# Optimization experiments

Hardware: AMD Instinct MI355X
Metric: run time of the kernel (lower is better)

Reference implementation:

```python
"""Hybrid bidirectional encoder trunk: 2 layers of parallel head groups
(short gated convolution mixer + bidirectional multi-scale retention in chunkwise
recurrent form) sharing one combined input projection and one output projection,
followed by a gated ConvFFN channel mixer; pre-RMSNorm, plain residuals, final RMSNorm.

Inputs:  x (BATCH, SEQ, D_MODEL) float32, positions (BATCH, SEQ) int32, parameters.
Output:  (BATCH, SEQ, D_MODEL).
"""
import jax, jax.numpy as jnp
from jax import lax
import numpy as np

D_MODEL = 4096
BATCH = 4
SEQ = 4096
DEPTH = 2

MIX_WIDTH = D_MODEL
CONV_WIDTH = MIX_WIDTH // 2
CONV_GROUPS = 16
RET_WIDTH = MIX_WIDTH - CONV_WIDTH
RET_HEADS = 8
RET_HEAD_DIM = RET_WIDTH // RET_HEADS
CHUNK = 128
SHORT_CONV = 3
D_FF = 256 * ((8 * D_MODEL // 3 + 255) // 256)
ROPE_BASE = 10000.0
EPS = 1e-6
IN_COLS = 3 * CONV_WIDTH + 4 * RET_WIDTH


def rmsnorm(x, g):
    xf = x.astype(jnp.float32)
    y = xf * lax.rsqrt(jnp.mean(xf * xf, axis=-1, keepdims=True) + EPS)
    return (y * g.astype(jnp.float32)).astype(x.dtype)


def dwconv3(x, w, b):
    xp = jnp.pad(x, ((0, 0), (1, 1), (0, 0)))
    return xp[:, :-2] * w[0] + xp[:, 1:-1] * w[1] + xp[:, 2:] * w[2] + b


def rotary(t, cos, sin):
    t1, t2 = jnp.split(t, 2, axis=-1)
    return jnp.concatenate([t1 * cos - t2 * sin, t2 * cos + t1 * sin], axis=-1)


def bidir_retention(q, k, v, log_gamma):
    """Chunkwise-recurrent bidirectional retention.
    o_n = sum_{m<=n} gf^(n-m) q_n.k_m v_m + sum_{m>n} gb^(m-n) q_n.k_m v_m
    q,k,v (B,S,H,D); log_gamma (2,H) float32 (forward, backward). Returns (B,S,H,D)."""
    b, s, h, d = q.shape
    n = s // CHUNK

    def chunks(t):
        return t.reshape(b, n, CHUNK, h, d).transpose(0, 3, 1, 2, 4)

    q, k, v = chunks(q), chunks(k), chunks(v)
    lf = log_gamma[0][:, None]
    lb = log_gamma[1][:, None]
    pos = jnp.arange(CHUNK, dtype=jnp.float32)
    rel = pos[:, None] - pos[None, :]
    dec = jnp.where(rel >= 0,
                    jnp.exp(lf[:, :, None] * jnp.maximum(rel, 0.0)),
                    jnp.exp(lb[:, :, None] * jnp.maximum(-rel, 0.0)))
    scores = jnp.einsum('bhnid,bhnjd->bhnij', q, k) * dec[None, :, None]
    o = jnp.einsum('bhnij,bhnje->bhnie', scores, v)
    wk_f = jnp.exp(lf * (CHUNK - 1 - pos))
    wk_b = jnp.exp(lb * pos)
    kv_f = jnp.einsum('bhncd,bhnce->bhnde', k * wk_f[None, :, None, :, None], v)
    kv_b = jnp.einsum('bhncd,bhnce->bhnde', k * wk_b[None, :, None, :, None], v)
    g_chunk_f = jnp.exp(lf * CHUNK)[None, :, :, None]
    g_chunk_b = jnp.exp(lb * CHUNK)[None, :, :, None]

    def step_f(state, kv):
        return state * g_chunk_f + kv, state

    def step_b(state, kv):
        return state * g_chunk_b + kv, state

    zeros = jnp.zeros(kv_f.shape[:2] + kv_f.shape[3:], kv_f.dtype)
    _, state_f = lax.scan(step_f, zeros, jnp.moveaxis(kv_f, 2, 0))
    _, state_b = lax.scan(step_b, zeros, jnp.moveaxis(kv_b, 2, 0), reverse=True)
    state_f = jnp.moveaxis(state_f, 0, 2)
    state_b = jnp.moveaxis(state_b, 0, 2)
    wq_f = jnp.exp(lf * (pos + 1.0))[None, :, None, :, None]
    wq_b = jnp.exp(lb * (CHUNK - pos))[None, :, None, :, None]
    o = o + wq_f * jnp.einsum('bhnid,bhnde->bhnie', q, state_f) \
          + wq_b * jnp.einsum('bhnid,bhnde->bhnie', q, state_b)
    return o.transpose(0, 2, 3, 1, 4).reshape(b, s, h, d)


def setup_inputs(seed: int = 0) -> dict:
    key = jax.random.key(seed)
    ks = jax.random.split(key, 18)
    f32 = jnp.float32
    nrm = lambda k, shape, scale: jax.random.normal(k, shape, f32) * scale
    base_logit = jnp.asarray(np.log(2.0 ** (5 + np.arange(RET_HEADS)) - 1.0), f32)
    return {
        "x": nrm(ks[0], (BATCH, SEQ, D_MODEL), 1.0),
        "positions": jnp.broadcast_to(jnp.arange(SEQ, dtype=jnp.int32), (BATCH, SEQ)),
        "norm1_g": 1.0 + nrm(ks[1], (DEPTH, D_MODEL), 0.02),
        "w_in": nrm(ks[2], (DEPTH, D_MODEL, IN_COLS), D_MODEL ** -0.5),
        "conv_a_w": nrm(ks[3], (DEPTH, SHORT_CONV, CONV_WIDTH), SHORT_CONV ** -0.5),
        "conv_a_b": nrm(ks[4], (DEPTH, CONV_WIDTH), 0.02),
        "beta_a": 1.0 + nrm(ks[5], (DEPTH, CONV_WIDTH), 0.02),
        "ret_decay_logit": base_logit + nrm(ks[6], (DEPTH, 2, RET_HEADS), 0.05),
        "ret_gn_g": 1.0 + nrm(ks[7], (DEPTH, RET_WIDTH), 0.02),
        "w_out": nrm(ks[8], (DEPTH, MIX_WIDTH, D_MODEL), MIX_WIDTH ** -0.5),
        "norm2_g": 1.0 + nrm(ks[9], (DEPTH, D_MODEL), 0.02),
        "w_gate": nrm(ks[10], (DEPTH, D_MODEL, D_FF), D_MODEL ** -0.5),
        "w_up": nrm(ks[11], (DEPTH, D_MODEL, D_FF), D_MODEL ** -0.5),
        "ffn_conv_w": nrm(ks[12], (DEPTH, SHORT_CONV, D_FF), SHORT_CONV ** -0.5),
        "ffn_conv_b": nrm(ks[13], (DEPTH, D_FF), 0.02),
        "w_down": nrm(ks[14], (DEPTH, D_FF, D_MODEL), D_FF ** -0.5),
        "norm_f_g": 1.0 + nrm(ks[15], (D_MODEL,), 0.02),
    }


def reference(x, positions, norm1_g, w_in, conv_a_w, conv_a_b, beta_a, ret_decay_logit,
              ret_gn_g, w_out, norm2_g, w_gate, w_up, ffn_conv_w, ffn_conv_b, w_down,
              norm_f_g):
    b, s, _ = x.shape
    half = RET_HEAD_DIM // 2
    inv_freq = ROPE_BASE ** (-jnp.arange(half, dtype=jnp.float32) / half)
    ang = positions.astype(jnp.float32)[..., None] * inv_freq
    cos = jnp.cos(ang)[:, :, None, :].astype(x.dtype)
    sin = jnp.sin(ang)[:, :, None, :].astype(x.dtype)
    split_pts = [CONV_WIDTH, 2 * CONV_WIDTH, 3 * CONV_WIDTH,
                 3 * CONV_WIDTH + RET_WIDTH, 3 * CONV_WIDTH + 2 * RET_WIDTH,
                 3 * CONV_WIDTH + 3 * RET_WIDTH]

    for l in range(DEPTH):
        h = rmsnorm(x, norm1_g[l])
        proj = h @ w_in[l]
        a_b, a_c, a_x, r_q, r_k, r_v, r_g = jnp.split(proj, split_pts, axis=-1)
        ya = a_b * dwconv3(a_c * a_x, conv_a_w[l], conv_a_b[l])
        ya = rmsnorm(ya.reshape(b, s, CONV_GROUPS, CONV_WIDTH // CONV_GROUPS),
                     jnp.ones((), jnp.float32)).reshape(b, s, CONV_WIDTH) * beta_a[l]
        q = rotary(r_q.reshape(b, s, RET_HEADS, RET_HEAD_DIM), cos, sin) * (RET_HEAD_DIM ** -0.5)
        k = rotary(r_k.reshape(b, s, RET_HEADS, RET_HEAD_DIM), cos, sin)
        v = r_v.reshape(b, s, RET_HEADS, RET_HEAD_DIM)
        log_gamma = jax.nn.log_sigmoid(ret_decay_logit[l].astype(jnp.float32))
        o = bidir_retention(q, k, v, log_gamma).astype(jnp.float32)
        mu = jnp.mean(o, axis=-1, keepdims=True)
        var = jnp.mean(jnp.square(o - mu), axis=-1, keepdims=True)
        o = ((o - mu) * lax.rsqrt(var + EPS)).reshape(b, s, RET_WIDTH) * ret_gn_g[l]
        yr = o.astype(x.dtype) * jax.nn.silu(r_g)
        y = jnp.concatenate([ya.astype(x.dtype), yr], axis=-1) @ w_out[l]
        x = x + y
        h = rmsnorm(x, norm2_g[l])
        gate = dwconv3(h @ w_gate[l], ffn_conv_w[l], ffn_conv_b[l])
        x = x + (jax.nn.silu(gate) * (h @ w_up[l])) @ w_down[l]

    return rmsnorm(x, norm_f_g)
```

## Files before the change

### kernel.hip

```cpp
#include <hip/hip_runtime.h>
#include <cstdio>
#include <cstdint>

#ifndef PH_MASK
#define PH_MASK 0x3ff
#endif
#define PHON(k) ((PH_MASK >> (k)) & 1)
#ifndef PH_REPEAT
#define PH_REPEAT 0
#endif
#define PHREP(k) (((PH_REPEAT >> (k)) & 1) ? 2 : 1)
#ifndef MK_SPLIT
#define MK_SPLIT 0
#endif

namespace pg8 {
#define PG8_LAS __attribute__((address_space(3)))
typedef unsigned short bf16_t;
typedef short bf16x8 __attribute__((ext_vector_type(8)));
typedef float f32x4 __attribute__((ext_vector_type(4)));
typedef unsigned u32x4 __attribute__((ext_vector_type(4)));
constexpr int BM = 256, BK = 64, HALF = 128, HTB = HALF * BK * 2  , STAGE_BYTES = 8 * HTB, NXCD = 8, WGM = 8;

__host__ __device__ __forceinline__ int lds_byte(int r, int c) { const int st = (r >> 4) * 2 + (c >> 5), rr = r & 15, cc = c & 31, ob = rr * 64 + cc * 2; return st * 1024 + (ob ^ (((ob >> 9) & 1) << 5)); }
// ... 16 lines not shown
    __device__ __forceinline__ void done(const Unit&) const {}
};

#ifndef PROBE_GEMM
#define PROBE_GEMM 0
#endif
struct ProbeOrder : StaticOrder {
    __host__ __device__ bool next(int i, Unit& u) const { const bool ok = StaticOrder::next(i, u); if (PROBE_GEMM == 2) { u.pm = 0; u.pn = 0; } return ok; }
};
__device__ __forceinline__ unsigned cvt_pk_bf16(float lo, float hi) { unsigned r; asm volatile("v_cvt_pk_bf16_f32 %0, %1, %2" : "=v"(r) : "v"(lo), "v"(hi)); return r; }
__device__ __forceinline__ u32x4 pack8(const f32x4 a, const f32x4 b) { u32x4 w; w.x = cvt_pk_bf16(a[0], a[1]); w.y = cvt_pk_bf16(a[2], a[3]); w.z = cvt_pk_bf16(b[0], b[1]); w.w = cvt_pk_bf16(b[2], b[3]); return w; }

struct EpiIn {
    static constexpr bool PERM = true, AFTER_DRAIN = false;
    bf16_t* O; int ldc; const float* rstd; const float* cosb; const float* sinb;
    __device__ __forceinline__ void operator()(const f32x4 (&acc)[2][2][4][2], const Unit& u, int wr, int wc, int fr, int fq) const {
        asm volatile("" : "+v"(fr), "+v"(fq));
        const int row0 = u.pm * BM + wr * 64 + fr, col0 = u.pn * BM + wc * 32 + 8 * fq, typ = u.pn >> 3;
        const bool rot = (typ == 3) || (typ == 5); const float osc = (typ == 3) ? 0.0625f : 1.0f;
#pragma unroll
        for (int ai = 0; ai < 2; ++ai)
#pragma unroll
            for (int m = 0; m < 4; ++m) { const int row = row0 + ai * HALF + m * 16; const float rs = rstd[row]; bf16_t* rowp = O + (size_t)row * ldc + col0;
                if (rot) { const float sc = rs * osc; const float* cp = cosb + (size_t)row * 128 + wc * 32 + 8 * fq; const float* sp = sinb + (size_t)row * 128 + wc * 32 + 8 * fq;
                    const f32x4 c0 = *(const f32x4*)cp, c1 = *(const f32x4*)(cp + 4), s0 = *(const f32x4*)sp, s1 = *(const f32x4*)(sp + 4);
                    const f32x4 a0 = acc[ai][0][m][0] * sc, a1 = acc[ai][0][m][1] * sc, b0 = acc[ai][1][m][0] * sc, b1 = acc[ai][1][m][1] * sc;
                    *(u32x4*)(rowp) = pack8(a0 * c0 - b0 * s0, a1 * c1 - b1 * s1);
                    *(u32x4*)(rowp + HALF) = pack8(b0 * c0 + a0 * s0, b1 * c1 + a1 * s1);
                } else {
#pragma unroll
                    for (int bj = 0; bj < 2; ++bj) *(u32x4*)(rowp + bj * HALF) = pack8(acc[ai][bj][m][0] * rs, acc[ai][bj][m][1] * rs);
                } }
    }
};
struct EpiKV {
    static constexpr bool PERM = true, AFTER_DRAIN = false;
    bf16_t* KFT; bf16_t* KBT; bf16_t* VT; int ldc; const float* rstd; const float* cosT; const float* sinT; const float* lgam;
    __device__ __forceinline__ void operator()(const f32x4 (&acc)[2][2][4][2], const Unit& u, int wr, int wc, int fr, int fq) const {
        asm volatile("" : "+v"(fr), "+v"(fq));
        const int tok0 = u.pn * BM + wc * 32 + 8 * fq;
        if (u.pm < 8) {
            const int h = u.pm; const float lf = lgam[h], lb = lgam[8 + h];
#pragma unroll
            for (int bj = 0; bj < 2; ++bj) { const int tok = tok0 + bj * HALF; const f32x4 r0 = *(const f32x4*)(rstd + tok), r1 = *(const f32x4*)(rstd + tok + 4);
                f32x4 wf0, wf1, wb0, wb1; const int cpos = wc * 32 + 8 * fq;
#pragma unroll
                for (int j = 0; j < 4; ++j) { wf0[j] = __expf(lf * (float)(127 - (cpos + j))); wf1[j] = __expf(lf * (float)(127 - (cpos + 4 + j))); wb0[j] = __expf(lb * (float)(cpos + j)); wb1[j] = __expf(lb * (float)(cpos + 4 + j)); }
#pragma unroll
                for (int m = 0; m < 4; ++m) { const int d = wr * 64 + m * 16 + fr;
                    const float* cp = cosT + (size_t)d * ldc + tok; const float* sp = sinT + (size_t)d * ldc + tok;
                    const f32x4 c0 = *(const f32x4*)cp, c1 = *(const f32x4*)(cp + 4), s0 = *(const f32x4*)sp, s1 = *(const f32x4*)(sp + 4);
                    const f32x4 a0 = acc[0][bj][m][0] * r0, a1 = acc[0][bj][m][1] * r1, b0 = acc[1][bj][m][0] * r0, b1 = acc[1][bj][m][1] * r1;
                    const f32x4 o10 = a0 * c0 - b0 * s0, o11 = a1 * c1 - b1 * s1, o20 = b0 * c0 + a0 * s0, o21 = b1 * c1 + a1 * s1;
                    const size_t off1 = (size_t)(h * 256 + d) * ldc + tok, off2 = off1 + (size_t)128 * ldc;
                    *(u32x4*)(KFT + off1) = pack8(o10 * wf0, o11 * wf1); *(u32x4*)(KFT + off2) = pack8(o20 * wf0, o21 * wf1);
                    *(u32x4*)(KBT + off1) = pack8(o10 * wb0, o11 * wb1); *(u32x4*)(KBT + off2) = pack8(o20 * wb0, o21 * wb1); } }
        } else {
            const int rowb = (u.pm - 8) * BM + wr * 64 + fr;
#pragma unroll
            for (int bj = 0; bj < 2; ++bj) { const int tok = tok0 + bj * HALF; const f32x4 r0 = *(const f32x4*)(rstd + tok), r1 = *(const f32x4*)(rstd + tok + 4);
#pragma unroll
                for (int ai = 0; ai < 2; ++ai)
#pragma unroll
                    for (int m = 0; m < 4; ++m) *(u32x4*)(VT + (size_t)(rowb + ai * HALF + m * 16) * ldc + tok) = pack8(acc[ai][bj][m][0] * r0, acc[ai][bj][m][1] * r1); }
        }
    }
};
struct EpiScale {
    static constexpr bool PERM = true, AFTER_DRAIN = false;
    bf16_t* O; int ldc; const float* rstd;
    __device__ __forceinline__ void operator()(const f32x4 (&acc)[2][2][4][2], const Unit& u, int wr, int wc, int fr, int fq) const {
        asm volatile("" : "+v"(fr), "+v"(fq));
        const int row0 = u.pm * BM + wr * 64 + fr, col0 = u.pn * BM + wc * 32 + 8 * fq;
#pragma unroll
        for (int ai = 0; ai < 2; ++ai)
#pragma unroll
            for (int m = 0; m < 4; ++m) { const int row = row0 + ai * HALF + m * 16; const float rs = rstd[row]; bf16_t* rowp = O + (size_t)row * ldc + col0;
#pragma unroll
                for (int bj = 0; bj < 2; ++bj) *(u32x4*)(rowp + bj * HALF) = pack8(acc[ai][bj][m][0] * rs, acc[ai][bj][m][1] * rs); }
    }
};
struct EpiRes {
    static constexpr bool PERM = true, AFTER_DRAIN = false;
    const float* xin; float* xout; bf16_t* xb; float* part; int ldc;
    __device__ __forceinline__ void operator()(const f32x4 (&acc)[2][2][4][2], const Unit& u, int wr, int wc, int fr, int fq) const {
        asm volatile("" : "+v"(fr), "+v"(fq));
        const int row0 = u.pm * BM + wr * 64 + fr, col0 = u.pn * BM + wc * 32 + 8 * fq;
#pragma unroll
        for (int ai = 0; ai < 2; ++ai)
#pragma unroll
            for (int m = 0; m < 4; ++m) { const int row = row0 + ai * HALF + m * 16; const size_t off = (size_t)row * ldc + col0; float ss = 0.f;
#pragma unroll
                for (int bj = 0; bj < 2; ++bj) { const f32x4 x0 = *(const f32x4*)(xin + off + bj * HALF), x1 = *(const f32x4*)(xin + off + bj * HALF + 4);
                    const f32x4 v0 = x0 + acc[ai][bj][m][0], v1 = x1 + acc[ai][bj][m][1];
                    *(f32x4*)(xout + off + bj * HALF) = v0; *(f32x4*)(xout + off + bj * HALF + 4) = v1; *(u32x4*)(xb + off + bj * HALF) = pack8(v0, v1);
                    ss += (v0[0] * v0[0] + v0[1] * v0[1]) + (v0[2] * v0[2] + v0[3] * v0[3]) + (v1[0] * v1[0] + v1[1] * v1[1]) + (v1[2] * v1[2] + v1[3] * v1[3]); }
                ss += __shfl_xor(ss, 16); ss += __shfl_xor(ss, 32);
                if (fq == 0) part[(size_t)row * 64 + u.pn * 4 + wc] = ss; }
    }
};

template <class Epi, class Sched, bool ALIGN_EPI = false, bool SP2 = false>
__device__ __forceinline__ void gemm_phase(PG8_LAS unsigned char* lds, const Gemm g, const Sched& S, const Epi& E) {
    int tid_ = threadIdx.x; asm volatile("" : "+v"(tid_));
    const int tid = tid_, wid = __builtin_amdgcn_readfirstlane(tid >> 6), lane = tid & 63, wr = wid >> 2, wc = wid & 3, fr = lane & 15, fq = lane >> 4;
    const int K = g.K, nt = K / BK;
    unsigned voffA[2], voffB[2];
#pragma unroll
    for (int i = 0; i < 2; ++i) { int R, C; stage_rc(tid * 16 + i * 8192, R, C); const int Rb = Epi::PERM ? ((R & ~31) + perm32(R & 31)) : R;
        voffA[i] = (unsigned)(R * K + C) * 2u; voffB[i] = (unsigned)(Rb * K + C) * 2u; }
    const size_t kstep = (size_t)(BK * 2);
    const size_t hstep = (size_t)HALF * K * 2;
    const size_t tstep = 2 * hstep;
    const unsigned ldsw = (unsigned)wid * 1024u;
    const int aoff = lds_byte(wr * 64 + fr, fq * 8), boff = lds_byte(wc * 32 + fr, fq * 8);
#define PG8_SA(b, h) (((b) * 2 + (h)) * HTB)
#define PG8_SB(b, h) ((4 + (b) * 2 + (h)) * HTB)
#define PG8_STAGE(bufoff, gbase, voff) do { _Pragma("unroll") for (int _i = 0; _i < 2; ++_i) \
        __builtin_amdgcn_global_load_lds((const unsigned*)((const char*)(gbase) + (voff)[_i]), (PG8_LAS unsigned*)(lds + (bufoff) + ldsw + _i * 8192), 16, 0, 0); } while (0)
#define PG8_LDA(dst, b, h) do { _Pragma("unroll") for (int m = 0; m < 4; ++m) _Pragma("unroll") for (int k = 0; k < 2; ++k) dst[m][k] = *(const PG8_LAS bf16x8*)(lds + PG8_SA(b, h) + aoff + m * 2048 + k * 1024); } while (0)
#define PG8_LDB(dst, b, h) do { _Pragma("unroll") for (int n = 0; n < 2; ++n) _Pragma("unroll") for (int k = 0; k < 2; ++k) dst[n][k] = *(const PG8_LAS bf16x8*)(lds + PG8_SB(b, h) + boff + n * 2048 + k * 1024); } while (0)
#define PG8_MMA(ai, bj, At, Bt) do { __builtin_amdgcn_s_setprio(1); _Pragma("unroll") for (int m = 0; m < 4; ++m) _Pragma("unroll") for (int n = 0; n < 2; ++n) _Pragma("unroll") for (int k = 0; k < 2; ++k) \
        acc[ai][bj][m][n] = __builtin_amdgcn_mfma_f32_16x16x32_bf16(Bt[n][k], At[m][k], acc[ai][bj][m][n], 0, 0, 0); __builtin_amdgcn_s_setprio(0); } while (0)
#define PG8_WAIT_V(n) asm volatile("s_waitcnt vmcnt(" #n ")" ::: "memory")
#define PG8_WAIT_L(n) asm volatile("s_waitcnt lgkmcnt(" #n ")" ::: "memory")
#define PG8_BAR __builtin_amdgcn_s_barrier()
#define PG8_SCHED __builtin_amdgcn_sched_barrier(0)
    Unit cur, nxt; int ui = 0;
    if (!S.next(0, cur)) return;
    f32x4 acc[2][2][4][2];
#pragma unroll
    for (int a = 0; a < 2; ++a)
#pragma unroll
        for (int b = 0; b < 2; ++b)
#pragma unroll
            for (int m = 0; m < 4; ++m)
#pragma unroll
                for (int n = 0; n < 2; ++n) acc[a][b][m][n] = (f32x4){0.f, 0.f, 0.f, 0.f};
    bf16x8 At[4][2], B0[2][2], B1[2][2];
    const char* cA = (const char*)g.A + (size_t)cur.pm * tstep; const char* cB = (const char*)g.Bt + (size_t)cur.pn * tstep;
    S.a_ready(cur);
    if constexpr (SP2) {
        PG8_STAGE(PG8_SB(0, 0), cB, voffB); PG8_STAGE(PG8_SB(0, 1), cB + hstep, voffB); PG8_STAGE(PG8_SA(0, 0), cA, voffA); PG8_STAGE(PG8_SA(0, 1), cA + hstep, voffA);
        if (wr == 1) PG8_BAR;
        PG8_WAIT_V(2); PG8_BAR;
        PG8_STAGE(PG8_SB(1, 0), cB + kstep, voffB); PG8_STAGE(PG8_SA(1, 0), cA + kstep, voffA); PG8_STAGE(PG8_SB(1, 1), cB + hstep + kstep, voffB);
        PG8_WAIT_V(6); PG8_BAR;
    } else {
// ... 296 lines not shown
#pragma unroll
            for (int j = 0; j < 16; ++j) ss += (v[j].x * v[j].x + v[j].y * v[j].y) + (v[j].z * v[j].z + v[j].w * v[j].w);
            ss = wave_sum(ss); if (F.lane == 0) F_rstd1[m] = 1.0f / sqrtf(ss * (1.0f / D) + EPS);
            bf16* o = F_XB + (size_t)m * D + 8 * F.lane;
#pragma unroll
            for (int j = 0; j < 8; ++j) *(v4u*)(o + 512 * j) = pg8::pack8(v[2 * j], v[2 * j + 1]); }
        { const int gt = gw * 64 + F.lane, NT = NGW * 64; const int j = gt & 127;
          const float inv = exp2f(-(float)j * (13.287712379549449f / 128.0f));
          for (int idx = gt; idx < M * 128; idx += NT) { const int m = idx >> 7; const float ang = (float)F_pos[m] * inv;
              const double a = (double)ang, k = rint(a * 0.15915494309189535), r = a - k * 6.283185307179586; const float rf = (float)r;
              const float c = cosf(rf), s = sinf(rf);
              F_cosb[idx] = c; F_sinb[idx] = s; F_cosT[(size_t)j * M + m] = c; F_sinT[(size_t)j * M + m] = s; } }
        if (blockIdx.x == 0 && F.tid < DEPTH * 2 * RH) { const float xl = F_dlogit[F.tid]; const float t = __expf(-xl);
            const float ser = t * (1.0f - t * (0.5f - t * (0.33333334f - t * (0.25f - t * 0.2f)))); F_lgam[F.tid] = -((t < 0.04f) ? ser : __logf(1.0f + t)); }
    } else rstd_from_part(F, F_rstd1);
}

__device__ __forceinline__ void mixer_a(Frame& F, int l) {
    const int gw = F.vcu * NWAVES + F.wave, NGW = F.G * NWAVES;
    for (int item = gw; item < (M / 32) * 4; item += NGW) {
        const int t0 = (item >> 2) * 32, c0 = (item & 3) * 512 + F.lane * 8;
        float w0[8], w1[8], w2[8], bb[8], be[8];
        { const float* cw = F_conv_a_w + (size_t)l * 3 * CW + c0; const float* cb = F_conv_a_b + (size_t)l * CW + c0; const float* bt = F_beta_a + (size_t)l * CW + c0;
#pragma unroll
          for (int j = 0; j < 8; ++j) { w0[j] = cw[j]; w1[j] = cw[CW + j]; w2[j] = cw[2 * CW + j]; bb[j] = cb[j]; be[j] = bt[j]; } }
        float pp[8], pc[8], pn[8];
        auto prod = [&](int t, float (&p)[8]) { const bf16* r = F_PROJ + (size_t)t * N1 + c0; float a[8], b[8]; unpack8(*(const v4u*)(r + COL_AC), a); unpack8(*(const v4u*)(r + COL_AX), b);
#pragma unroll
            for (int j = 0; j < 8; ++j) p[j] = a[j] * b[j]; };
        if ((t0 & (SEQ - 1)) == 0) {
#pragma unroll
            for (int j = 0; j < 8; ++j) pp[j] = 0.f;
        } else prod(t0 - 1, pp);
        prod(t0, pc);
        for (int t = t0; t < t0 + 32; ++t) {
            if ((t & (SEQ - 1)) == SEQ - 1) {
#pragma unroll
                for (int j = 0; j < 8; ++j) pn[j] = 0.f;
            } else prod(t + 1, pn);
            float ab[8], y[8]; unpack8(*(const v4u*)(F_PROJ + (size_t)t * N1 + COL_AB + c0), ab); float ss = 0.f;
#pragma unroll
            for (int j = 0; j < 8; ++j) { y[j] = ab[j] * (w0[j] * pp[j] + w1[j] * pc[j] + w2[j] * pn[j] + bb[j]); ss += y[j] * y[j]; }
            ss += __shfl_xor(ss, 1); ss += __shfl_xor(ss, 2); ss += __shfl_xor(ss, 4); ss += __shfl_xor(ss, 8);
            const float r = 1.0f / sqrtf(ss * (1.0f / 128.0f) + EPS);
            v4u o; o.x = pk2(y[0] * r * be[0], y[1] * r * be[1]); o.y = pk2(y[2] * r * be[2], y[3] * r * be[3]); o.z = pk2(y[4] * r * be[4], y[5] * r * be[5]); o.w = pk2(y[6] * r * be[6], y[7] * r * be[7]);
            *(v4u*)(F_YCAT + (size_t)t * D + c0) = o;
#pragma unroll
            for (int j = 0; j < 8; ++j) { pp[j] = pc[j]; pc[j] = pn[j]; }
        }
    }
}

#define MFMA32(a, b, c) __builtin_amdgcn_mfma_f32_32x32x16_bf16((a), (b), (c), 0, 0, 0)
__device__ __forceinline__ void scan_phase(Frame& F, int l) {
    const int gw = F.vcu * NWAVES + F.wave, NGW = F.G * NWAVES, li = F.lane & 31, hh = F.lane >> 5;
    for (int unit = gw; unit < BATCH * RH * 2 * 8 * 4; unit += NGW) {
        const int eq = unit & 3, dblk = (unit >> 2) & 7, dir = (unit >> 5) & 1, h = (unit >> 6) & 7, b = unit >> 9;
        const bf16* KT = (dir ? F_KBT : F_KFT) + (size_t)(h * HD + dblk * 32 + li) * M + (size_t)b * SEQ + 8 * hh;
        const bf16* VT = F_VT + (size_t)(h * HD + eq * 64 + li) * M + (size_t)b * SEQ + 8 * hh;
        bf16* ST = (dir ? F_SBT : F_SFT) + ((size_t)(b * RH + h) * NCH * HD + eq * 64 + li) * HD + dblk * 32 + 4 * hh;
        const float g128 = __expf(128.0f * F_lgam[l * 16 + dir * 8 + h]);
        f32x16 s0, s1;
#pragma unroll
        for (int r = 0; r < 16; ++r) { s0[r] = 0.f; s1[r] = 0.f; }
        for (int step = 0; step < NCH; ++step) {
            const int n = dir ? (NCH - 1 - step) : step;
            bf16* st = ST + (size_t)n * HD * HD;
#pragma unroll
            for (int g = 0; g < 4; ++g) { v2u a; a.x = pk2(s0[4 * g], s0[4 * g + 1]); a.y = pk2(s0[4 * g + 2], s0[4 * g + 3]); *(v2u*)(st + 8 * g) = a;
                v2u c; c.x = pk2(s1[4 * g], s1[4 * g + 1]); c.y = pk2(s1[4 * g + 2], s1[4 * g + 3]); *(v2u*)(st + 32 * HD + 8 * g) = c; }
#pragma unroll
            for (int r = 0; r < 16; ++r) { s0[r] *= g128; s1[r] *= g128; }
            const bf16* kt = KT + n * CHUNK; const bf16* vt = VT + n * CHUNK;
#pragma unroll
            for (int ks = 0; ks < 8; ++ks) { const bf16x8 a = *(const bf16x8*)(kt + 16 * ks), b0 = *(const bf16x8*)(vt + 16 * ks), b1 = *(const bf16x8*)(vt + (size_t)32 * M + 16 * ks);
                s0 = MFMA32(a, b0, s0); s1 = MFMA32(a, b1, s1); }
        }
    }
}

__device__ __forceinline__ void dma16(const char* g, LAS unsigned char* l) { __builtin_amdgcn_global_load_lds((const unsigned*)g, (LAS unsigned*)l, 16, 0, 0); }
__device__ __forceinline__ void intra_dma(Frame& F, const int kind, const int p, LAS unsigned char* dst, int b, int h, int n, int w, int lane) {
    const int tok0 = b * SEQ + n * CHUNK;
    if (kind == 4) {
        const int r0 = w * 4 + (lane >> 4), c = (lane & 15) ^ (r0 & 15);
        const char* g0 = (const char*)F_VT + ((size_t)(h * HD) * M + tok0) * 2 + c * 16;
#pragma unroll
        for (int q = 0; q < 4; ++q) { const int row = q * 32 + r0, e = 128 * (row >> 6) + 64 * p + (row & 63); dma16(g0 + (size_t)e * M * 2, dst + q * 8192 + w * 1024); }
    } else {
        const int r0 = w * 2 + (lane >> 5), c = (lane & 31) ^ (r0 & 15);
        if (kind == 0 || kind == 1) {
            const char* g0 = (const char*)F_PROJ + ((size_t)(tok0 + (kind == 1 ? 64 * p : 0) + r0) * N1 + (kind == 0 ? COL_Q : COL_K) + h * HD) * 2 + c * 16;
#pragma unroll
            for (int q = 0; q < (kind == 0 ? 8 : 4); ++q) dma16(g0 + (size_t)q * 16 * N1 * 2, dst + q * 8192 + w * 1024);
        } else {
            const char* g0 = (const char*)(kind == 2 ? F_SFT : F_SBT) + ((size_t)(b * RH + h) * NCH + n) * HD * HD * 2 + c * 16;
#pragma unroll
            for (int q = 0; q < 4; ++q) { const int row = q * 16 + r0, e = 128 * (row >> 5) + 32 * p + (row & 31); dma16(g0 + (size_t)e * HD * 2, dst + q * 8192 + w * 1024); }
        }
    }
}
__device__ __forceinline__ void intra_phase(Frame& F, int l) {
    LAS unsigned char* QS = F.lds + RING_OFF; LAS unsigned char* BUF = QS + 65536; LAS float* red1 = (LAS float*)(QS + 131072); LAS float* red2 = red1 + 256;
    const int w = F.wave, ib = w & 3, eh = w >> 2, li = F.lane & 31, hh = F.lane >> 5, sw = li & 15, yx = hh ^ sw;
    const float L2E = 1.4426950408889634f;
    const int nun = BATCH * RH * NCH;
    if (F.vcu < nun) { const int u0 = F.vcu; intra_dma(F, 0, 0, QS, u0 >> 8, (u0 >> 5) & 7, u0 & 31, w, F.lane); intra_dma(F, 1, 0, BUF, u0 >> 8, (u0 >> 5) & 7, u0 & 31, w, F.lane); }
    for (int unit = F.vcu; unit < nun; unit += F.G) {
        const int n = unit & 31, h = (unit >> 5) & 7, b = unit >> 8;
        const int nxt = unit + F.G; const bool has_next = nxt < nun; const int n2 = nxt & 31, h2 = (nxt >> 5) & 7, b2 = nxt >> 8;
        int i = 32 * ib + li; asm volatile("" : "+v"(i));
        const int tok0 = b * SEQ + n * CHUNK, tok = tok0 + i;
        const float lf = F_lgam[l * 16 + h], lb = F_lgam[l * 16 + 8 + h];
        const float lf2 = lf * L2E, lb2 = lb * L2E;
        const LAS unsigned char* qrow = QS + (32 * ib + li) * 512;
#define QF(s) (*(const LAS bf16x8*)(qrow + (((2 * (s)) ^ yx) << 4)))
        bf16x8 pf[4][2];
        f32x16 acc[4];
#pragma unroll
        for (int et = 0; et < 4; ++et)
#pragma unroll
            for (int r = 0; r < 16; ++r) acc[et][r] = 0.f;
#pragma unroll
        for (int t = 0; t < 12; ++t) {
            VM_WAIT(); __syncthreads();
            LAS unsigned char* nb = BUF + ((t + 1) & 1) * 32768; const LAS unsigned char* cb = BUF + (t & 1) * 32768;
            int ln = F.lane; asm volatile("" : "+v"(ln));
            if (t < 11) { const int t1 = t + 1; intra_dma(F, t1 < 2 ? 1 : (t1 < 6 ? 2 : (t1 < 10 ? 3 : 4)), t1 < 2 ? t1 : (t1 < 6 ? t1 - 2 : (t1 < 10 ? t1 - 6 : t1 - 10)), nb, b, h, n, w, ln); }
            else if (has_next) intra_dma(F, 1, 0, nb, b2, h2, n2, w, ln);
            if (t == 10 && has_next) intra_dma(F, 0, 0, QS, b2, h2, n2, w, ln);
            if (t < 2) {
#pragma unroll
                for (int jtl = 0; jtl < 2; ++jtl) { const int jt = 2 * t + jtl; const LAS unsigned char* krow = cb + (32 * jtl + li) * 512;
                    f32x16 sc;
#pragma unroll
                    for (int r = 0; r < 16; ++r) sc[r] = 0.f;
#pragma unroll
                    for (int s = 0; s < 16; ++s) { const bf16x8 a = *(const LAS bf16x8*)(krow + (((2 * s) ^ yx) << 4)); sc = MFMA32(a, QF(s), sc); }
#pragma unroll
                    for (int s2 = 0; s2 < 2; ++s2) {
                        float pv[8];
// ... 45 lines not shown
            for (int r = 0; r < 16; ++r) { const float dlt = acc[et][r] - mean; q += dlt * dlt; }
        q += __shfl_xor(q, 32);
        if (hh == 0) red2[w * 32 + li] = q;
        LDS_WAIT(); __syncthreads();
        const float rstd = 1.0f / sqrtf((red2[ib * 32 + li] + red2[(ib + 4) * 32 + li]) * (1.0f / HD) + EPS);
        { const float* gn = F_gn_g + (size_t)l * RW + h * HD; const bf16* gp = F_PROJ + (size_t)tok * N1 + COL_G + h * HD; bf16* yp = F_YCAT + (size_t)tok * D + CW + h * HD;
#pragma unroll
          for (int et = 0; et < 4; ++et)
#pragma unroll
              for (int g = 0; g < 4; ++g) { const int e4 = 128 * eh + 32 * et + 8 * g + 4 * hh; const f32x4 gv = *(const f32x4*)(gn + e4); const v2u gw2 = *(const v2u*)(gp + e4);
                  const float gt[4] = {bflo(gw2.x), bfhi(gw2.x), bflo(gw2.y), bfhi(gw2.y)}; float y[4];
#pragma unroll
                  for (int j = 0; j < 4; ++j) { const float sg = gt[j] / (1.0f + __expf(-gt[j])); y[j] = (acc[et][4 * g + j] - mean) * rstd * gv[j] * sg; }
                  v2u o; o.x = pk2(y[0], y[1]); o.y = pk2(y[2], y[3]); *(v2u*)(yp + e4) = o; } }
    }
    VM_WAIT(); __syncthreads();
}

__device__ __forceinline__ void act_phase(Frame& F, int l) {
    const int gw = F.vcu * NWAVES + F.wave, NGW = F.G * NWAVES;
    for (int item = gw; item < (M / 32) * 22; item += NGW) {
        const int tb = item / 22, cg = item - tb * 22; const int t0 = tb * 32, c0 = cg * 512 + F.lane * 8;
        if (c0 >= FF) continue;
        float w0[8], w1[8], w2[8], bb[8];
        { const float* cw = F_ffn_w + (size_t)l * 3 * FF + c0; const float* cb = F_ffn_b + (size_t)l * FF + c0;
#pragma unroll
          for (int j = 0; j < 8; ++j) { w0[j] = cw[j]; w1[j] = cw[FF + j]; w2[j] = cw[2 * FF + j]; bb[j] = cb[j]; } }
        float gp[8], gc[8], gn[8];
        if ((t0 & (SEQ - 1)) == 0) {
#pragma unroll
            for (int j = 0; j < 8; ++j) gp[j] = 0.f;
        } else unpack8(*(const v4u*)(F_GU + (size_t)(t0 - 1) * NGU + c0), gp);
        unpack8(*(const v4u*)(F_GU + (size_t)t0 * NGU + c0), gc);
        for (int t = t0; t < t0 + 32; ++t) {
            if ((t & (SEQ - 1)) == SEQ - 1) {
#pragma unroll
                for (int j = 0; j < 8; ++j) gn[j] = 0.f;
            } else unpack8(*(const v4u*)(F_GU + (size_t)(t + 1) * NGU + c0), gn);
            float u[8], y[8]; unpack8(*(const v4u*)(F_GU + (size_t)t * NGU + FF + c0), u);
#pragma unroll
            for (int j = 0; j < 8; ++j) { const float z = w0[j] * gp[j] + w1[j] * gc[j] + w2[j] * gn[j] + bb[j]; y[j] = z / (1.0f + __expf(-z)) * u[j]; }
            v4u o; o.x = pk2(y[0], y[1]); o.y = pk2(y[2], y[3]); o.z = pk2(y[4], y[5]); o.w = pk2(y[6], y[7]);
            *(v4u*)(F_ACT + (size_t)t * FF + c0) = o;
#pragma unroll
            for (int j = 0; j < 8; ++j) { gp[j] = gc[j]; gc[j] = gn[j]; }
        }
    }
}

__device__ __forceinline__ void final_phase(Frame& F) {
    const int gw = F.vcu * NWAVES + F.wave, NGW = F.G * NWAVES;
    for (int m = gw; m < M; m += NGW) {
        const float s = wave_sum(F_part[(size_t)m * 64 + F.lane]); const float rs = 1.0f / sqrtf(s * (1.0f / D) + EPS);
        float* xr = F_out + (size_t)m * D + 4 * F.lane; const float* gr = F_norm_f + 4 * F.lane;
#pragma unroll
        for (int j = 0; j < 16; ++j) { const f32x4 v = *(const f32x4*)(xr + 256 * j), g = *(const f32x4*)(gr + 256 * j); *(f32x4*)(xr + 256 * j) = v * rs * g; }
    }
}

constexpr int PH_PER_LAYER = 9, N_PHASES = DEPTH * PH_PER_LAYER + 1;

__global__ void __launch_bounds__(NWAVES * 64, 2) enc_fwd(Args args) {
    extern __shared__ __attribute__((aligned(16))) unsigned char lds[];
    Frame F;
    F.lds = (LAS unsigned char*)lds;
    volatile LAS unsigned* MISC = (volatile LAS unsigned*)(F.lds + MISC_OFF);
    F.tid = threadIdx.x; F.lane = F.tid & 63; F.wave = __builtin_amdgcn_readfirstlane(F.tid >> 6);
    F.G = gridDim.x; { const int bx = blockIdx.x; F.vcu = (F.G % 8 == 0) ? (bx % 8) * (F.G / 8) + bx / 8 : bx; }
    F.ap = (const __attribute__((address_space(4))) Args*)__builtin_amdgcn_kernarg_segment_ptr();
    unsigned char* ws = args.ws;
    for (int u = F.tid; u < (LDS_BYTES - LDSCTL_OFF) / 4; u += NWAVES * 64) ((LAS unsigned*)(F.lds + LDSCTL_OFF))[u] = 0u;
    __syncthreads();
    XcdBarrier bar; bar.bar = (unsigned*)(ws + WS_CTL) + CW_BAR; bar.x = 0; bar.st = nullptr;
#if !MK_SPLIT
    bar = xcd_barrier_post((unsigned*)(ws + WS_CTL) + CW_BAR, MISC + 8);
#define GRID_BAR() xcd_barrier(bar)
#else
#define GRID_BAR() do {} while (0)
#endif
    const int lo = args.ph_lo, hi = args.ph_hi;
#define IN(k) (lo <= (k) && (k) < hi)
#define SEAM(k) do { if (IN(k) && IN((k) + 1)) GRID_BAR(); } while (0)
    using namespace pg8;
    for (int l = 0; l < DEPTH; ++l) {
        const int pb = l * PH_PER_LAYER;
#define LAUNDER() do { F.tid = threadIdx.x; asm volatile("" : "+v"(F.tid), "+s"(F.ap)); F.lane = F.tid & 63; } while (0)
        if (PHON(0) && IN(pb + 0)) { for (int rp = 0; rp < PHREP(0); ++rp) { LAUNDER(); p0_phase(F, l); } } SEAM(pb + 0);
        if (PHON(1) && IN(pb + 1)) { LAUNDER();
            { Gemm g{F_XB, F_WIN, M, N1, D}; StaticOrder S; S.init(M, N1, F.G, (int)blockIdx.x); EpiIn E{F_PROJ, N1, F_rstd1, F_cosb, F_sinb};
              gemm_phase<EpiIn, StaticOrder, PG8_ALIGN, PG8_SP2>(F.lds + RING_OFF, g, S, E); }
            { Gemm g{F_WIN + (size_t)COL_K * D, F_XB, 2 * RW, M, D}; StaticOrder S; S.init(2 * RW, M, F.G, (int)blockIdx.x); EpiKV E{F_KFT, F_KBT, F_VT, M, F_rstd1, F_cosT, F_sinT, F_lgam + l * 16};
              gemm_phase<EpiKV, StaticOrder, PG8_ALIGN, PG8_SP2>(F.lds + RING_OFF, g, S, E); }
        } SEAM(pb + 1);
        if (PHON(2) && IN(pb + 2)) { for (int rp = 0; rp < PHREP(2); ++rp) { LAUNDER(); mixer_a(F, l); scan_phase(F, l); } } SEAM(pb + 2);
        if (PHON(3) && IN(pb + 3)) { for (int rp = 0; rp < PHREP(3); ++rp) { LAUNDER(); intra_phase(F, l); } } SEAM(pb + 3);
        if (PHON(4) && IN(pb + 4)) { LAUNDER(); Gemm g{F_YCAT, F_WOUT, M, D, D}; StaticOrder S; S.init(M, D, F.G, (int)blockIdx.x); EpiRes E{l == 0 ? F_x : F_out, F_out, F_XB, F_part, D};
            gemm_phase<EpiRes, StaticOrder, PG8_ALIGN, PG8_SP2>(F.lds + RING_OFF, g, S, E); } SEAM(pb + 4);
        if (PHON(5) && IN(pb + 5)) { for (int rp = 0; rp < PHREP(5); ++rp) { LAUNDER(); rstd_from_part(F, F_rstd2); } } SEAM(pb + 5);
        if (PHON(6) && IN(pb + 6)) { LAUNDER(); Gemm g{F_XB, F_WGU, M, NGU, D}; StaticOrder S; S.init(M, NGU, F.G, (int)blockIdx.x); EpiScale E{F_GU, NGU, F_rstd2};
            gemm_phase<EpiScale, StaticOrder, PG8_ALIGN, PG8_SP2>(F.lds + RING_OFF, g, S, E); } SEAM(pb + 6);
#if PROBE_GEMM
        if (IN(pb + 6)) { GRID_BAR(); LAUNDER(); Gemm g{F_XB, F_WGU, M, FF, D}; ProbeOrder S; S.init(M, FF, F.G, (int)blockIdx.x); EpiScale E{F_ACT, FF, F_rstd2};
            gemm_phase<EpiScale, ProbeOrder, PG8_ALIGN, PG8_SP2>(F.lds + RING_OFF, g, S, E); GRID_BAR(); }
#endif
        if (PHON(7) && IN(pb + 7)) { for (int rp = 0; rp < PHREP(7); ++rp) { LAUNDER(); act_phase(F, l); } } SEAM(pb + 7);
        if (PHON(8) && IN(pb + 8)) { LAUNDER(); Gemm g{F_ACT, F_WDN, M, D, FF}; StaticOrder S; S.init(M, D, F.G, (int)blockIdx.x); EpiRes E{F_out, F_out, F_XB, F_part, D};
            gemm_phase<EpiRes, StaticOrder, PG8_ALIGN, PG8_SP2>(F.lds + RING_OFF, g, S, E); } SEAM(pb + 8);
    }
    if (PHON(9) && IN(N_PHASES - 1)) { LAUNDER(); final_phase(F); }
#undef IN
#undef SEAM
}

extern "C" void kernel_launch(void* const* d_in, const int* in_sizes, int n_in, void* d_out, int out_size, void* d_ws, size_t ws_size, hipStream_t stream) {
    static int grid = 0;
    if (grid == 0) {
        if (n_in != 17 || in_sizes[0] != M * D || out_size != M * D || ws_size < WS_END) { fprintf(stderr, "kernel_launch: unexpected shapes (n_in %d, in0 %d, out %d, ws %zu < %zu?)\n", n_in, n_in > 0 ? in_sizes[0] : -1, out_size, ws_size, (size_t)WS_END); grid = -1; return; }
        int dev = 0, cus = 0, per_cu = 0;
        if (hipGetDevice(&dev) != hipSuccess || hipDeviceGetAttribute(&cus, hipDeviceAttributeMultiprocessorCount, dev) != hipSuccess) { grid = -1; return; }
        if (hipFuncSetAttribute((const void*)enc_fwd, hipFuncAttributeMaxDynamicSharedMemorySize, LDS_BYTES) != hipSuccess) { fprintf(stderr, "kernel_launch: hipFuncSetAttribute failed\n"); grid = -1; return; }
        if (hipOccupancyMaxActiveBlocksPerMultiprocessor(&per_cu, (const void*)enc_fwd, NWAVES * 64, LDS_BYTES) != hipSuccess || per_cu < 1) fprintf(stderr, "kernel_launch: occupancy query reports %d\n", per_cu);
        (void)hipGetLastError();
        grid = cus;
    }
    if (grid < 0) return;
    if (hipMemsetAsync((char*)d_ws + WS_CTL, 0, CTL_ZERO_BYTES, stream) != hipSuccess) { fprintf(stderr, "kernel_launch: memset failed\n"); return; }
    Args a{};
    for (int i = 0; i < 17; ++i) a.in[i] = d_in[i];
    a.out = (float*)d_out; a.ws = (unsigned char*)d_ws;
#if MK_SPLIT
    for (int p = 0; p < N_PHASES; ++p) { a.ph_lo = p; a.ph_hi = p + 1; hipLaunchKernelGGL(enc_fwd, dim3(grid), dim3(NWAVES * 64), LDS_BYTES, stream, a); }
#else
    a.ph_lo = 0; a.ph_hi = N_PHASES;
    hipLaunchKernelGGL(enc_fwd, dim3(grid), dim3(NWAVES * 64), LDS_BYTES, stream, a);
#endif
    const hipError_t le = hipPeekAtLastError();
    if (le != hipSuccess) fprintf(stderr, "kernel_launch: launch failed: %s\n", hipGetErrorName(le));
}
```

Before: 13.89 ms.

## Chunk-major K/V layout, prefetched scan, bf16-only residual stream

Stores the transposed K and V retention tensors in a chunk-contiguous layout (batch, head, chunk, dim, token), so the scan and intra-chunk loads read contiguous 128-token blocks. The chunk scan now double-buffers its fragment loads, issuing the next chunk's loads while the MFMAs for the current one run. The residual stream is no longer kept as an fp32 copy: layers after the first read and write only the bf16 residual, and the final norm reads bf16. This cuts global memory traffic at the cost of residual precision. It also adds PHREP repeat loops used for timing probes.

```diff
diff --git a/kernel.hip b/kernel.hip
--- a/kernel.hip
+++ b/kernel.hip
@@ -92,17 +92,16 @@
                     const f32x4 c0 = *(const f32x4*)cp, c1 = *(const f32x4*)(cp + 4), s0 = *(const f32x4*)sp, s1 = *(const f32x4*)(sp + 4);
                     const f32x4 a0 = acc[0][bj][m][0] * r0, a1 = acc[0][bj][m][1] * r1, b0 = acc[1][bj][m][0] * r0, b1 = acc[1][bj][m][1] * r1;
                     const f32x4 o10 = a0 * c0 - b0 * s0, o11 = a1 * c1 - b1 * s1, o20 = b0 * c0 + a0 * s0, o21 = b1 * c1 + a1 * s1;
-                    const size_t off1 = (size_t)(h * 256 + d) * ldc + tok, off2 = off1 + (size_t)128 * ldc;
+                    const size_t off1 = ((size_t)((tok >> 12) * 8 + h) * 32 + ((tok >> 7) & 31)) * 32768 + (size_t)d * 128 + (tok & 127), off2 = off1 + (size_t)128 * 128;
                     *(u32x4*)(KFT + off1) = pack8(o10 * wf0, o11 * wf1); *(u32x4*)(KFT + off2) = pack8(o20 * wf0, o21 * wf1);
                     *(u32x4*)(KBT + off1) = pack8(o10 * wb0, o11 * wb1); *(u32x4*)(KBT + off2) = pack8(o20 * wb0, o21 * wb1); } }
         } else {
-            const int rowb = (u.pm - 8) * BM + wr * 64 + fr;
 #pragma unroll
             for (int bj = 0; bj < 2; ++bj) { const int tok = tok0 + bj * HALF; const f32x4 r0 = *(const f32x4*)(rstd + tok), r1 = *(const f32x4*)(rstd + tok + 4);
 #pragma unroll
                 for (int ai = 0; ai < 2; ++ai)
 #pragma unroll
-                    for (int m = 0; m < 4; ++m) *(u32x4*)(VT + (size_t)(rowb + ai * HALF + m * 16) * ldc + tok) = pack8(acc[ai][bj][m][0] * r0, acc[ai][bj][m][1] * r1); }
+                    for (int m = 0; m < 4; ++m) *(u32x4*)(VT + ((size_t)((tok >> 12) * 8 + (u.pm - 8)) * 32 + ((tok >> 7) & 31)) * 32768 + (size_t)(wr * 64 + fr + ai * HALF + m * 16) * 128 + (tok & 127)) = pack8(acc[ai][bj][m][0] * r0, acc[ai][bj][m][1] * r1); }
         }
     }
 };
@@ -122,7 +121,7 @@
 };
 struct EpiRes {
     static constexpr bool PERM = true, AFTER_DRAIN = false;
-    const float* xin; float* xout; bf16_t* xb; float* part; int ldc;
+    const float* xin32; bf16_t* xb; float* part; int ldc;
     __device__ __forceinline__ void operator()(const f32x4 (&acc)[2][2][4][2], const Unit& u, int wr, int wc, int fr, int fq) const {
         asm volatile("" : "+v"(fr), "+v"(fq));
         const int row0 = u.pm * BM + wr * 64 + fr, col0 = u.pn * BM + wc * 32 + 8 * fq;
@@ -131,9 +130,13 @@
 #pragma unroll
             for (int m = 0; m < 4; ++m) { const int row = row0 + ai * HALF + m * 16; const size_t off = (size_t)row * ldc + col0; float ss = 0.f;
 #pragma unroll
-                for (int bj = 0; bj < 2; ++bj) { const f32x4 x0 = *(const f32x4*)(xin + off + bj * HALF), x1 = *(const f32x4*)(xin + off + bj * HALF + 4);
+                for (int bj = 0; bj < 2; ++bj) { f32x4 x0, x1;
+                    if (xin32) { x0 = *(const f32x4*)(xin32 + off + bj * HALF); x1 = *(const f32x4*)(xin32 + off + bj * HALF + 4); }
+                    else { const u32x4 w = *(const u32x4*)(xb + off + bj * HALF);
+                        x0 = (f32x4){__uint_as_float(w.x << 16), __uint_as_float(w.x & 0xffff0000u), __uint_as_float(w.y << 16), __uint_as_float(w.y & 0xffff0000u)};
+                        x1 = (f32x4){__uint_as_float(w.z << 16), __uint_as_float(w.z & 0xffff0000u), __uint_as_float(w.w << 16), __uint_as_float(w.w & 0xffff0000u)}; }
                     const f32x4 v0 = x0 + acc[ai][bj][m][0], v1 = x1 + acc[ai][bj][m][1];
-                    *(f32x4*)(xout + off + bj * HALF) = v0; *(f32x4*)(xout + off + bj * HALF + 4) = v1; *(u32x4*)(xb + off + bj * HALF) = pack8(v0, v1);
+                    *(u32x4*)(xb + off + bj * HALF) = pack8(v0, v1);
                     ss += (v0[0] * v0[0] + v0[1] * v0[1]) + (v0[2] * v0[2] + v0[3] * v0[3]) + (v1[0] * v1[0] + v1[1] * v1[1]) + (v1[2] * v1[2] + v1[3] * v1[3]); }
                 ss += __shfl_xor(ss, 16); ss += __shfl_xor(ss, 32);
                 if (fq == 0) part[(size_t)row * 64 + u.pn * 4 + wc] = ss; }
@@ -536,29 +539,40 @@
 }
 
 #define MFMA32(a, b, c) __builtin_amdgcn_mfma_f32_32x32x16_bf16((a), (b), (c), 0, 0, 0)
+struct ScanFrags { bf16x8 a[4], b0[4], b1[4]; };
+__device__ __forceinline__ void scan_load(ScanFrags& f, const bf16* kt, const bf16* vt, const int half) {
+#pragma unroll
+    for (int k = 0; k < 4; ++k) { const int ks = 4 * half + k; f.a[k] = *(const bf16x8*)(kt + 16 * ks); f.b0[k] = *(const bf16x8*)(vt + 16 * ks); f.b1[k] = *(const bf16x8*)(vt + 32 * CHUNK + 16 * ks); }
+}
 __device__ __forceinline__ void scan_phase(Frame& F, int l) {
     const int gw = F.vcu * NWAVES + F.wave, NGW = F.G * NWAVES, li = F.lane & 31, hh = F.lane >> 5;
     for (int unit = gw; unit < BATCH * RH * 2 * 8 * 4; unit += NGW) {
         const int eq = unit & 3, dblk = (unit >> 2) & 7, dir = (unit >> 5) & 1, h = (unit >> 6) & 7, b = unit >> 9;
-        const bf16* KT = (dir ? F_KBT : F_KFT) + (size_t)(h * HD + dblk * 32 + li) * M + (size_t)b * SEQ + 8 * hh;
-        const bf16* VT = F_VT + (size_t)(h * HD + eq * 64 + li) * M + (size_t)b * SEQ + 8 * hh;
+        const size_t blk0 = (size_t)(b * RH + h) * NCH * (HD * CHUNK);
+        const bf16* KT = (dir ? F_KBT : F_KFT) + blk0 + (size_t)(dblk * 32 + li) * CHUNK + 8 * hh;
+        const bf16* VT = F_VT + blk0 + (size_t)(eq * 64 + li) * CHUNK + 8 * hh;
         bf16* ST = (dir ? F_SBT : F_SFT) + ((size_t)(b * RH + h) * NCH * HD + eq * 64 + li) * HD + dblk * 32 + 4 * hh;
         const float g128 = __expf(128.0f * F_lgam[l * 16 + dir * 8 + h]);
         f32x16 s0, s1;
 #pragma unroll
         for (int r = 0; r < 16; ++r) { s0[r] = 0.f; s1[r] = 0.f; }
+        ScanFrags fa, fb;
+        { const int n0 = dir ? (NCH - 1) : 0; scan_load(fa, KT + (size_t)n0 * HD * CHUNK, VT + (size_t)n0 * HD * CHUNK, 0); }
         for (int step = 0; step < NCH; ++step) {
-            const int n = dir ? (NCH - 1 - step) : step;
+            const int n = dir ? (NCH - 1 - step) : step, nn = dir ? (n - 1) : (n + 1);
+            const bf16* kt = KT + (size_t)n * HD * CHUNK; const bf16* vt = VT + (size_t)n * HD * CHUNK;
+            scan_load(fb, kt, vt, 1);
             bf16* st = ST + (size_t)n * HD * HD;
 #pragma unroll
             for (int g = 0; g < 4; ++g) { v2u a; a.x = pk2(s0[4 * g], s0[4 * g + 1]); a.y = pk2(s0[4 * g + 2], s0[4 * g + 3]); *(v2u*)(st + 8 * g) = a;
                 v2u c; c.x = pk2(s1[4 * g], s1[4 * g + 1]); c.y = pk2(s1[4 * g + 2], s1[4 * g + 3]); *(v2u*)(st + 32 * HD + 8 * g) = c; }
 #pragma unroll
             for (int r = 0; r < 16; ++r) { s0[r] *= g128; s1[r] *= g128; }
-            const bf16* kt = KT + n * CHUNK; const bf16* vt = VT + n * CHUNK;
-#pragma unroll
-            for (int ks = 0; ks < 8; ++ks) { const bf16x8 a = *(const bf16x8*)(kt + 16 * ks), b0 = *(const bf16x8*)(vt + 16 * ks), b1 = *(const bf16x8*)(vt + (size_t)32 * M + 16 * ks);
-                s0 = MFMA32(a, b0, s0); s1 = MFMA32(a, b1, s1); }
+#pragma unroll
+            for (int k = 0; k < 4; ++k) { s0 = MFMA32(fa.a[k], fa.b0[k], s0); s1 = MFMA32(fa.a[k], fa.b1[k], s1); }
+            if (step + 1 < NCH) scan_load(fa, KT + (size_t)nn * HD * CHUNK, VT + (size_t)nn * HD * CHUNK, 0);
+#pragma unroll
+            for (int k = 0; k < 4; ++k) { s0 = MFMA32(fb.a[k], fb.b0[k], s0); s1 = MFMA32(fb.a[k], fb.b1[k], s1); }
         }
     }
 }
@@ -568,9 +582,9 @@
     const int tok0 = b * SEQ + n * CHUNK;
     if (kind == 4) {
         const int r0 = w * 4 + (lane >> 4), c = (lane & 15) ^ (r0 & 15);
-        const char* g0 = (const char*)F_VT + ((size_t)(h * HD) * M + tok0) * 2 + c * 16;
-#pragma unroll
-        for (int q = 0; q < 4; ++q) { const int row = q * 32 + r0, e = 128 * (row >> 6) + 64 * p + (row & 63); dma16(g0 + (size_t)e * M * 2, dst + q * 8192 + w * 1024); }
+        const char* g0 = (const char*)F_VT + (((size_t)(b * RH + h) * NCH + n) * (HD * CHUNK)) * 2 + c * 16;
+#pragma unroll
+        for (int q = 0; q < 4; ++q) { const int row = q * 32 + r0, e = 128 * (row >> 6) + 64 * p + (row & 63); dma16(g0 + (size_t)e * CHUNK * 2, dst + q * 8192 + w * 1024); }
     } else {
         const int r0 = w * 2 + (lane >> 5), c = (lane & 31) ^ (r0 & 15);
         if (kind == 0 || kind == 1) {
@@ -722,9 +736,11 @@
     const int gw = F.vcu * NWAVES + F.wave, NGW = F.G * NWAVES;
     for (int m = gw; m < M; m += NGW) {
         const float s = wave_sum(F_part[(size_t)m * 64 + F.lane]); const float rs = 1.0f / sqrtf(s * (1.0f / D) + EPS);
-        float* xr = F_out + (size_t)m * D + 4 * F.lane; const float* gr = F_norm_f + 4 * F.lane;
-#pragma unroll
-        for (int j = 0; j < 16; ++j) { const f32x4 v = *(const f32x4*)(xr + 256 * j), g = *(const f32x4*)(gr + 256 * j); *(f32x4*)(xr + 256 * j) = v * rs * g; }
+        const bf16* xr = F_XB + (size_t)m * D + 8 * F.lane; float* orow = F_out + (size_t)m * D + 8 * F.lane; const float* gr = F_norm_f + 8 * F.lane;
+#pragma unroll
+        for (int j = 0; j < 8; ++j) { float v[8]; unpack8(*(const v4u*)(xr + 512 * j), v); const f32x4 g0 = *(const f32x4*)(gr + 512 * j), g1 = *(const f32x4*)(gr + 512 * j + 4);
+            *(f32x4*)(orow + 512 * j) = (f32x4){v[0] * rs * g0[0], v[1] * rs * g0[1], v[2] * rs * g0[2], v[3] * rs * g0[3]};
+            *(f32x4*)(orow + 512 * j + 4) = (f32x4){v[4] * rs * g1[0], v[5] * rs * g1[1], v[6] * rs * g1[2], v[7] * rs * g1[3]}; }
     }
 }
 
@@ -756,25 +772,25 @@
         const int pb = l * PH_PER_LAYER;
 #define LAUNDER() do { F.tid = threadIdx.x; asm volatile("" : "+v"(F.tid), "+s"(F.ap)); F.lane = F.tid & 63; } while (0)
         if (PHON(0) && IN(pb + 0)) { for (int rp = 0; rp < PHREP(0); ++rp) { LAUNDER(); p0_phase(F, l); } } SEAM(pb + 0);
-        if (PHON(1) && IN(pb + 1)) { LAUNDER();
+        if (PHON(1) && IN(pb + 1)) for (int rp = 0; rp < PHREP(1); ++rp) { LAUNDER();
             { Gemm g{F_XB, F_WIN, M, N1, D}; StaticOrder S; S.init(M, N1, F.G, (int)blockIdx.x); EpiIn E{F_PROJ, N1, F_rstd1, F_cosb, F_sinb};
               gemm_phase<EpiIn, StaticOrder, PG8_ALIGN, PG8_SP2>(F.lds + RING_OFF, g, S, E); }
             { Gemm g{F_WIN + (size_t)COL_K * D, F_XB, 2 * RW, M, D}; StaticOrder S; S.init(2 * RW, M, F.G, (int)blockIdx.x); EpiKV E{F_KFT, F_KBT, F_VT, M, F_rstd1, F_cosT, F_sinT, F_lgam + l * 16};
               gemm_phase<EpiKV, StaticOrder, PG8_ALIGN, PG8_SP2>(F.lds + RING_OFF, g, S, E); }
         } SEAM(pb + 1);
-        if (PHON(2) && IN(pb + 2)) { for (int rp = 0; rp < PHREP(2); ++rp) { LAUNDER(); mixer_a(F, l); scan_phase(F, l); } } SEAM(pb + 2);
+        if (PHON(2) && IN(pb + 2)) { for (int rp = 0; rp < PHREP(2); ++rp) { LAUNDER(); for (int r2 = 0; r2 < PHREP(10); ++r2) mixer_a(F, l); for (int r2 = 0; r2 < PHREP(11); ++r2) scan_phase(F, l); } } SEAM(pb + 2);
         if (PHON(3) && IN(pb + 3)) { for (int rp = 0; rp < PHREP(3); ++rp) { LAUNDER(); intra_phase(F, l); } } SEAM(pb + 3);
-        if (PHON(4) && IN(pb + 4)) { LAUNDER(); Gemm g{F_YCAT, F_WOUT, M, D, D}; StaticOrder S; S.init(M, D, F.G, (int)blockIdx.x); EpiRes E{l == 0 ? F_x : F_out, F_out, F_XB, F_part, D};
+        if (PHON(4) && IN(pb + 4)) for (int rp = 0; rp < PHREP(4); ++rp) { LAUNDER(); Gemm g{F_YCAT, F_WOUT, M, D, D}; StaticOrder S; S.init(M, D, F.G, (int)blockIdx.x); EpiRes E{l == 0 ? F_x : nullptr, F_XB, F_part, D};
             gemm_phase<EpiRes, StaticOrder, PG8_ALIGN, PG8_SP2>(F.lds + RING_OFF, g, S, E); } SEAM(pb + 4);
         if (PHON(5) && IN(pb + 5)) { for (int rp = 0; rp < PHREP(5); ++rp) { LAUNDER(); rstd_from_part(F, F_rstd2); } } SEAM(pb + 5);
-        if (PHON(6) && IN(pb + 6)) { LAUNDER(); Gemm g{F_XB, F_WGU, M, NGU, D}; StaticOrder S; S.init(M, NGU, F.G, (int)blockIdx.x); EpiScale E{F_GU, NGU, F_rstd2};
+        if (PHON(6) && IN(pb + 6)) for (int rp = 0; rp < PHREP(6); ++rp) { LAUNDER(); Gemm g{F_XB, F_WGU, M, NGU, D}; StaticOrder S; S.init(M, NGU, F.G, (int)blockIdx.x); EpiScale E{F_GU, NGU, F_rstd2};
             gemm_phase<EpiScale, StaticOrder, PG8_ALIGN, PG8_SP2>(F.lds + RING_OFF, g, S, E); } SEAM(pb + 6);
 #if PROBE_GEMM
         if (IN(pb + 6)) { GRID_BAR(); LAUNDER(); Gemm g{F_XB, F_WGU, M, FF, D}; ProbeOrder S; S.init(M, FF, F.G, (int)blockIdx.x); EpiScale E{F_ACT, FF, F_rstd2};
             gemm_phase<EpiScale, ProbeOrder, PG8_ALIGN, PG8_SP2>(F.lds + RING_OFF, g, S, E); GRID_BAR(); }
 #endif
         if (PHON(7) && IN(pb + 7)) { for (int rp = 0; rp < PHREP(7); ++rp) { LAUNDER(); act_phase(F, l); } } SEAM(pb + 7);
-        if (PHON(8) && IN(pb + 8)) { LAUNDER(); Gemm g{F_ACT, F_WDN, M, D, FF}; StaticOrder S; S.init(M, D, F.G, (int)blockIdx.x); EpiRes E{F_out, F_out, F_XB, F_part, D};
+        if (PHON(8) && IN(pb + 8)) for (int rp = 0; rp < PHREP(8); ++rp) { LAUNDER(); Gemm g{F_ACT, F_WDN, M, D, FF}; StaticOrder S; S.init(M, D, F.G, (int)blockIdx.x); EpiRes E{nullptr, F_XB, F_part, D};
             gemm_phase<EpiRes, StaticOrder, PG8_ALIGN, PG8_SP2>(F.lds + RING_OFF, g, S, E); } SEAM(pb + 8);
     }
     if (PHON(9) && IN(N_PHASES - 1)) { LAUNDER(); final_phase(F); }
```

Result: faster. 13.37 ms (-3.7%).
